# Optimization experiments

Hardware: AMD Instinct MI355X
Metric: run time of the kernel (lower is better)

## Reference

```python
import math
import jax, jax.numpy as jnp
from jax import lax


D_MODEL = 1024
BATCH = 8
SEQ = 2048
DEPTH = 1
DEC_BATCH = 128
DEC_SEQ = 4
PAST_LEN = 16384

D_SSM = D_MODEL
SSM_HEAD_DIM = 64
SSM_HEADS = D_SSM // SSM_HEAD_DIM
SSM_GROUPS = 2
SSM_STATE = 128
SSM_CONV = 4
SSM_CHUNK = 128
D_XBC = D_SSM + 2 * SSM_GROUPS * SSM_STATE
D_POOL = D_MODEL
POOL_WINDOWS = (2, 4, 8, 16)
POOL_GROUPS = len(POOL_WINDOWS)
POOL_GROUP_DIM = D_POOL // POOL_GROUPS
POOL_HIST = max(POOL_WINDOWS) - 1
D_MIX = D_SSM + D_POOL
D_IN_PROJ = D_SSM + D_XBC + SSM_HEADS + D_POOL
N_MEM = 256
MEM_HEADS = 4
MEM_HEAD_DIM = D_MODEL // MEM_HEADS
D_FF = 2816
FFN_CONV = 3
EPS = 1e-6


def rmsnorm(x, g):
    xf = x.astype(jnp.float32)
    y = xf * lax.rsqrt(jnp.mean(xf * xf, axis=-1, keepdims=True) + EPS)
    return (y * g.astype(jnp.float32)).astype(x.dtype)


def gated_group_rmsnorm(y, z, g):
    shp = y.shape
    t = (y * jax.nn.silu(z)).astype(jnp.float32).reshape(shp[:-1] + (SSM_GROUPS, shp[-1] // SSM_GROUPS))
    t = t * lax.rsqrt(jnp.mean(t * t, axis=-1, keepdims=True) + EPS)
    return (t.reshape(shp) * g.astype(jnp.float32)).astype(y.dtype)


def causal_dwconv(prev, x, w, b):
    width = w.shape[0]
    seqlen = x.shape[1]
    ext = jnp.concatenate([prev, x], axis=1)
    y = b + sum(ext[:, k:k + seqlen] * w[k] for k in range(width))
    return y, ext[:, ext.shape[1] - (width - 1):]


def ssd_chunked(x, dt, a, b_in, c_in, h0):
    bsz, seqlen, n_heads, hd = x.shape
    n_groups, n_state = b_in.shape[2], b_in.shape[3]
    rep = n_heads // n_groups
    q = min(SSM_CHUNK, seqlen)
    nc = -(-seqlen // q)
    pad = nc * q - seqlen
    f32 = jnp.float32

    def chunked(t):
        t = jnp.pad(t.astype(f32), [(0, 0), (0, pad)] + [(0, 0)] * (t.ndim - 2))
        return t.reshape((bsz, nc, q) + t.shape[2:])

    xdt = chunked(x * dt[..., None]).reshape(bsz, nc, q, n_groups, rep, hd)
    da = chunked(dt * a).reshape(bsz, nc, q, n_groups, rep)
    bc = chunked(b_in)
    cc = chunked(c_in)
    acs = jnp.cumsum(da, axis=2)
    seg = acs[:, :, :, None] - acs[:, :, None, :]
    causal = jnp.tril(jnp.ones((q, q), dtype=bool))[None, None, :, :, None, None]
    decay = jnp.where(causal, jnp.exp(jnp.where(causal, seg, 0.0)), 0.0)
    cb = jnp.einsum('bclgn,bcsgn->bclsg', cc, bc)
    y_diag = jnp.einsum('bclsg,bclsgr,bcsgrp->bclgrp', cb, decay, xdt)
    decay_end = jnp.exp(acs[:, :, -1:] - acs)
    chunk_states = jnp.einsum('bcsgn,bcsgr,bcsgrp->bcgrpn', bc, decay_end, xdt)
    chunk_decay = jnp.exp(acs[:, :, -1])

    def step(h, inp):
        s, dcy = inp
        return h * dcy[..., None, None] + s, h

    h_init = h0.astype(f32).reshape(bsz, n_groups, rep, hd, n_state)
    h_final, h_prev = lax.scan(step, h_init, (jnp.moveaxis(chunk_states, 1, 0), jnp.moveaxis(chunk_decay, 1, 0)))
    h_prev = jnp.moveaxis(h_prev, 0, 1)
    y_off = jnp.einsum('bclgn,bcgrpn,bclgr->bclgrp', cc, h_prev, jnp.exp(acs))
    y = (y_diag + y_off).reshape(bsz, nc * q, n_heads, hd)[:, :seqlen]
    return y.astype(x.dtype), h_final.reshape(bsz, n_heads, hd, n_state).astype(h0.dtype)


def multiscale_pool(prev, v, start):
    seqlen = v.shape[1]
    ext = jnp.concatenate([prev, v], axis=1)
    cs = jnp.pad(jnp.cumsum(ext.astype(jnp.float32), axis=1), [(0, 0), (1, 0), (0, 0)])
    pos = start + jnp.arange(seqlen)
    e = POOL_HIST + 1
    outs = []
    for gi, w in enumerate(POOL_WINDOWS):
        lo, hi = gi * POOL_GROUP_DIM, (gi + 1) * POOL_GROUP_DIM
        win = cs[:, e:e + seqlen, lo:hi] - cs[:, e - w:e - w + seqlen, lo:hi]
        cnt = jnp.minimum(pos + 1, w).astype(jnp.float32)[None, :, None]
        outs.append(win / cnt)
    pooled = jnp.concatenate(outs, axis=-1) - v.astype(jnp.float32)
    return pooled.astype(v.dtype), ext[:, ext.shape[1] - POOL_HIST:]


def memory_kv(mem, norm_memkv, w_mk, w_mv):
    bsz = mem.shape[0]
    hm = rmsnorm(mem, norm_memkv)
    k = (hm @ w_mk).reshape(bsz, N_MEM, MEM_HEADS, MEM_HEAD_DIM)
    v = (hm @ w_mv).reshape(bsz, N_MEM, MEM_HEADS, MEM_HEAD_DIM)
    return k, v


def hybrid_layer(x, mem_k, mem_v, ssm_h, conv_buf, pool_buf, ffn_buf, start,
                 norm_mix, w_in, ssm_conv_w, ssm_conv_b, ssm_dt_bias, ssm_a_log, ssm_d, ssm_norm,
                 w_pool, pool_scale, w_out, norm_mem, w_mq, w_mo,
                 norm_ffn, w_up, ffn_conv_w, ffn_conv_b, w_down):
    bsz, seqlen, _ = x.shape
    f32 = jnp.float32
    h = rmsnorm(x, norm_mix)
    proj = h @ w_in
    z, xbc, dt_raw, v_pool = jnp.split(proj, [D_SSM, D_SSM + D_XBC, D_SSM + D_XBC + SSM_HEADS], axis=-1)
    xbc, conv_new = causal_dwconv(conv_buf, xbc, ssm_conv_w, ssm_conv_b)
    xbc = jax.nn.silu(xbc)
    xs, b_ssm, c_ssm = jnp.split(xbc, [D_SSM, D_SSM + SSM_GROUPS * SSM_STATE], axis=-1)
    xs = xs.reshape(bsz, seqlen, SSM_HEADS, SSM_HEAD_DIM)
    dt = jax.nn.softplus((dt_raw + ssm_dt_bias).astype(f32))
    a = -jnp.exp(ssm_a_log.astype(f32))
    y, ssm_new = ssd_chunked(xs, dt, a,
                             b_ssm.reshape(bsz, seqlen, SSM_GROUPS, SSM_STATE),
                             c_ssm.reshape(bsz, seqlen, SSM_GROUPS, SSM_STATE), ssm_h)
    y = y + xs * ssm_d[:, None]
    y = gated_group_rmsnorm(y.reshape(bsz, seqlen, D_SSM), z, ssm_norm)
    pooled, pool_new = multiscale_pool(pool_buf, v_pool, start)
    pooled = jnp.einsum('blgc,gcd->blgd', pooled.reshape(bsz, seqlen, POOL_GROUPS, POOL_GROUP_DIM), w_pool)
    pooled = pooled.reshape(bsz, seqlen, D_POOL) * pool_scale
    x = x + jnp.concatenate([y, pooled], axis=-1) @ w_out
    h = rmsnorm(x, norm_mem)
    qm = (h @ w_mq).reshape(bsz, seqlen, MEM_HEADS, MEM_HEAD_DIM)
    s = jnp.einsum('blhd,bmhd->bhlm', qm, mem_k).astype(f32) * (MEM_HEAD_DIM ** -0.5)
    pr = jax.nn.softmax(s, axis=-1).astype(x.dtype)
    o = jnp.einsum('bhlm,bmhd->blhd', pr, mem_v).reshape(bsz, seqlen, D_MODEL)
    x = x + o @ w_mo
    h = rmsnorm(x, norm_ffn)
    u = h @ w_up
    u, ffn_new = causal_dwconv(ffn_buf, u, ffn_conv_w, ffn_conv_b)
    g, val = jnp.split(u, [D_FF], axis=-1)
    x = x + (jax.nn.silu(g) * val) @ w_down
    return x, ssm_new, conv_new, pool_new, ffn_new


def setup_inputs(seed: int = 0) -> dict:
    key = jax.random.key(seed)
    ks = iter(jax.random.split(key, 48))
    f32 = jnp.float32

    def nrm(shape, scale):
        return jax.random.normal(next(ks), shape, f32) * scale

    def gain(shape):
        return 1.0 + nrm(shape, 0.02)

    dt0 = jnp.exp(jax.random.uniform(next(ks), (DEPTH, SSM_HEADS), f32)
                  * (math.log(0.1) - math.log(0.001)) + math.log(0.001))
    dt_bias = dt0 + jnp.log(-jnp.expm1(-dt0))
    a_log = jnp.log(jax.random.uniform(next(ks), (DEPTH, SSM_HEADS), f32, 1.0, 16.0))
    return {
        'x_prompt': nrm((BATCH, SEQ, D_MODEL), 1.0),
        'x_sample': nrm((DEC_BATCH, DEC_SEQ, D_MODEL), 1.0),
        'mem_prompt': nrm((BATCH, N_MEM, D_MODEL), 1.0),
        'state_ssm': nrm((DEPTH, DEC_BATCH, SSM_HEADS, SSM_HEAD_DIM, SSM_STATE), 0.1),
        'state_ssm_conv': nrm((DEPTH, DEC_BATCH, SSM_CONV - 1, D_XBC), 1.0),
        'state_pool': nrm((DEPTH, DEC_BATCH, POOL_HIST, D_POOL), 1.0),
        'state_ffn_conv': nrm((DEPTH, DEC_BATCH, FFN_CONV - 1, 2 * D_FF), 1.0),
        'cache_mem_k': nrm((DEPTH, DEC_BATCH, N_MEM, MEM_HEADS, MEM_HEAD_DIM), 1.0),
        'cache_mem_v': nrm((DEPTH, DEC_BATCH, N_MEM, MEM_HEADS, MEM_HEAD_DIM), 1.0),
        'norm_mix': gain((DEPTH, D_MODEL)),
        'w_in': nrm((DEPTH, D_MODEL, D_IN_PROJ), D_MODEL ** -0.5),
        'ssm_conv_w': nrm((DEPTH, SSM_CONV, D_XBC), 0.5),
        'ssm_conv_b': nrm((DEPTH, D_XBC), 0.02),
        'ssm_dt_bias': dt_bias,
        'ssm_a_log': a_log,
        'ssm_d': 1.0 + nrm((DEPTH, SSM_HEADS), 0.1),
        'ssm_norm': gain((DEPTH, D_SSM)),
        'w_pool': nrm((DEPTH, POOL_GROUPS, POOL_GROUP_DIM, POOL_GROUP_DIM), POOL_GROUP_DIM ** -0.5),
        'pool_scale': 1.0 + nrm((DEPTH, D_POOL), 0.1),
        'w_out': nrm((DEPTH, D_MIX, D_MODEL), D_MIX ** -0.5),
        'norm_mem': gain((DEPTH, D_MODEL)),
        'norm_memkv': gain((DEPTH, D_MODEL)),
        'w_mq': nrm((DEPTH, D_MODEL, D_MODEL), D_MODEL ** -0.5),
        'w_mk': nrm((DEPTH, D_MODEL, D_MODEL), D_MODEL ** -0.5),
        'w_mv': nrm((DEPTH, D_MODEL, D_MODEL), D_MODEL ** -0.5),
        'w_mo': nrm((DEPTH, D_MODEL, D_MODEL), D_MODEL ** -0.5),
        'norm_ffn': gain((DEPTH, D_MODEL)),
        'w_up': nrm((DEPTH, D_MODEL, 2 * D_FF), D_MODEL ** -0.5),
        'ffn_conv_w': nrm((DEPTH, FFN_CONV, 2 * D_FF), 0.5),
        'ffn_conv_b': nrm((DEPTH, 2 * D_FF), 0.02),
        'w_down': nrm((DEPTH, D_FF, D_MODEL), D_FF ** -0.5),
        'final_norm': gain((D_MODEL,)),
    }


def reference(x_prompt, x_sample, mem_prompt, state_ssm, state_ssm_conv, state_pool, state_ffn_conv,
              cache_mem_k, cache_mem_v,
              norm_mix, w_in, ssm_conv_w, ssm_conv_b, ssm_dt_bias, ssm_a_log, ssm_d, ssm_norm,
              w_pool, pool_scale, w_out, norm_mem, norm_memkv, w_mq, w_mk, w_mv, w_mo,
              norm_ffn, w_up, ffn_conv_w, ffn_conv_b, w_down, final_norm):
    layer_params = [norm_mix, w_in, ssm_conv_w, ssm_conv_b, ssm_dt_bias, ssm_a_log, ssm_d, ssm_norm,
                    w_pool, pool_scale, w_out, norm_mem, w_mq, w_mo,
# ... rest of the reference not shown
```

## Files before the change

### kernel.hip

```cpp
#include <hip/hip_runtime.h>
#include <hip/hip_cooperative_groups.h>
#include <cstdio>
namespace cg = cooperative_groups;

typedef unsigned short bf16_t;
typedef short bf16x8 __attribute__((ext_vector_type(8)));
typedef short s16x4 __attribute__((ext_vector_type(4)));
typedef float f32x4 __attribute__((ext_vector_type(4)));
typedef unsigned u32x4 __attribute__((ext_vector_type(4)));
typedef unsigned u32x2 __attribute__((ext_vector_type(2)));
#define LDSB __attribute__((address_space(3)))

constexpr int TP = 16384, TS = 512, TT = TP + TS;
constexpr int NTHR = 512;
constexpr int LDS_BYTES = 139264 + 256;
constexpr float EPS = 1e-6f;
#ifndef PHASE_MASK
#define PHASE_MASK 0xFFFF
#endif
#ifndef REPEAT_MASK
#define REPEAT_MASK 0
#endif
#ifndef PROBE3
#define PROBE3 0
// ... 18 lines not shown
constexpr size_t W_WIN = 0;
constexpr size_t W_WPOOL = W_WIN + (size_t)3584 * 1024 * 2;
constexpr size_t W_WOUT = W_WPOOL + (size_t)4 * 256 * 256 * 2;
constexpr size_t W_WMQ = W_WOUT + (size_t)1024 * 2048 * 2;
constexpr size_t W_WMK = W_WMQ + (size_t)1024 * 1024 * 2;
constexpr size_t W_WMV = W_WMK + (size_t)1024 * 1024 * 2;
constexpr size_t W_WMO = W_WMV + (size_t)1024 * 1024 * 2;
constexpr size_t W_WUP = W_WMO + (size_t)1024 * 1024 * 2;
constexpr size_t W_WDOWN = W_WUP + (size_t)5632 * 1024 * 2;
constexpr size_t W_H = W_WDOWN + (size_t)1024 * 2816 * 2;
constexpr size_t W_HM = W_H + (size_t)TT * 1024 * 2;
constexpr size_t W_KB = W_HM + (size_t)2048 * 1024 * 2;
constexpr size_t W_VT = W_KB + (size_t)2048 * 1024 * 2;
constexpr size_t W_DT = W_VT + (size_t)2048 * 1024 * 2;
constexpr size_t W_XRES = W_DT + (size_t)TT * 16 * 4;
constexpr size_t W_ARENA = W_XRES + (size_t)TT * 1024 * 4;
constexpr size_t W_Z = W_ARENA;
constexpr size_t W_PROJ2 = W_Z + (size_t)TT * 1024 * 2;
constexpr size_t W_XACT = W_PROJ2 + (size_t)TT * 2560 * 2;
constexpr size_t W_POOLED = W_XACT + (size_t)TT * 1536 * 2;
constexpr size_t W_Y = W_POOLED + (size_t)TT * 1024 * 2;
constexpr size_t W_MIX = W_Y + (size_t)TT * 1024 * 2;
constexpr size_t W_END_A = W_MIX + (size_t)TT * 2048 * 2;
constexpr size_t W_Q = W_PROJ2;
constexpr size_t W_P = W_Q + (size_t)TT * 1024 * 2;
constexpr size_t W_O = W_P + (size_t)TP * 1024 * 2;
constexpr size_t W_U = W_ARENA;
constexpr size_t W_ACT = W_U + (size_t)TT * 5632 * 2;
constexpr size_t W_END_C = W_ACT + (size_t)TT * 2816 * 2;
constexpr size_t W_BAR = W_END_A;
constexpr size_t W_SS1 = W_BAR + 16384;
constexpr size_t W_SS2 = W_SS1 + (size_t)TT * 4;
constexpr size_t W_SS3 = W_SS2 + (size_t)TT * 4;
constexpr size_t W_TOTAL = W_SS3 + (size_t)TT * 4;
static_assert(W_O + (size_t)TT * 1024 * 2 <= W_POOLED, "era B overflow");
static_assert(W_END_C <= W_END_A, "era C overflow");

struct Params {
    const float *x_prompt, *x_sample, *mem_prompt, *state_ssm, *state_conv, *state_pool, *state_ffn, *cache_k, *cache_v;
    const float *norm_mix, *w_in, *conv_w, *conv_b, *dt_bias, *a_log, *ssm_d, *ssm_norm, *w_pool, *pool_scale, *w_out;
    const float *norm_mem, *norm_memkv, *w_mq, *w_mk, *w_mv, *w_mo, *norm_ffn, *w_up, *ffn_w, *ffn_b, *w_down, *final_norm;
    float* out;
    char* ws;
    int ph_lo, ph_hi;
};

typedef const __attribute__((address_space(4))) Params* PP;

__device__ __forceinline__ unsigned pk2(float lo, float hi) { unsigned r; asm("v_cvt_pk_bf16_f32 %0, %1, %2" : "=v"(r) : "v"(lo), "v"(hi)); return r; }
__device__ __forceinline__ bf16_t f2bf(float f) { return (bf16_t)(pk2(f, 0.f) & 0xffffu); }
__device__ __forceinline__ float bf2f(bf16_t b) { return __uint_as_float(((unsigned)b) << 16); }
__device__ __forceinline__ float bflo(unsigned u) { return __uint_as_float(u << 16); }
__device__ __forceinline__ float bfhi(unsigned u) { return __uint_as_float(u & 0xffff0000u); }
__device__ __forceinline__ void unpack8(u32x4 v, float (&f)[8]) {
    f[0] = bflo(v.x); f[1] = bfhi(v.x); f[2] = bflo(v.y); f[3] = bfhi(v.y); f[4] = bflo(v.z); f[5] = bfhi(v.z); f[6] = bflo(v.w); f[7] = bfhi(v.w);
}
__device__ __forceinline__ u32x4 pack8(const float (&f)[8]) { u32x4 r; r.x = pk2(f[0], f[1]); r.y = pk2(f[2], f[3]); r.z = pk2(f[4], f[5]); r.w = pk2(f[6], f[7]); return r; }
__device__ __forceinline__ float wave_sum(float v) {
#pragma unroll
    for (int o = 1; o < 64; o <<= 1) v += __shfl_xor(v, o);
    return v;
}
__device__ __forceinline__ float wave_max(float v) {
#pragma unroll
    for (int o = 1; o < 64; o <<= 1) v = fmaxf(v, __shfl_xor(v, o));
    return v;
}
__device__ __forceinline__ float silu_f(float x) { return x / (1.0f + __expf(-x)); }

constexpr int HTB = 128 * 64 * 2;
__device__ __forceinline__ int lds_byte(int r, int c) { const int st = (r >> 4) * 2 + (c >> 5), rr = r & 15, cc = c & 31, ob = rr * 64 + cc * 2; return st * 1024 + (ob ^ (((ob >> 9) & 1) << 5)); }
__device__ __forceinline__ void stage_rc(int b, int& R, int& C) { const int st = b / 1024, sb = b % 1024, swz = sb ^ (((sb >> 9) & 1) << 5); R = (st >> 1) * 16 + swz / 64; C = (st & 1) * 32 + (swz % 64) / 2; }

enum { E_PROJ = 0, E_MEMKV, E_POOL, E_OUT, E_Q, E_QK, E_PV, E_MO, E_UP, E_DOWN };

template <int EK>
__device__ __forceinline__ float epi_apply(PP P, int row, int col, f32x4 v) {
    char* ws = P->ws;
    if constexpr (EK == E_PROJ) {
        u32x2 o; o.x = pk2(v[0], v[1]); o.y = pk2(v[2], v[3]);
        if (col < 1024) *(u32x2*)((bf16_t*)(ws + W_Z) + (size_t)row * 1024 + col) = o;
        else *(u32x2*)((bf16_t*)(ws + W_PROJ2) + (size_t)row * 2560 + (col - 1024)) = o;
    } else if constexpr (EK == E_MEMKV) {
        if (col < 1024) {
            *(f32x4*)(P->out + O_MK + (size_t)row * 1024 + col) = v;
            u32x2 o; o.x = pk2(v[0], v[1]); o.y = pk2(v[2], v[3]);
            *(u32x2*)((bf16_t*)(ws + W_KB) + (size_t)row * 1024 + col) = o;
        } else {
            const int c = col - 1024;
            *(f32x4*)(P->out + O_MV + (size_t)row * 1024 + c) = v;
            const int b = row >> 8, m = row & 255, hh = c >> 8, d = c & 255;
            bf16_t* vt = (bf16_t*)(ws + W_VT) + ((size_t)(b * 4 + hh) * 256 + d) * 256 + m;
#pragma unroll
            for (int j = 0; j < 4; ++j) vt[j * 256] = f2bf(v[j]);
        }
    } else if constexpr (EK == E_POOL) {
        const f32x4 sc = *(const f32x4*)(P->pool_scale + col);
        u32x2 o; o.x = pk2(v[0] * sc[0], v[1] * sc[1]); o.y = pk2(v[2] * sc[2], v[3] * sc[3]);
        *(u32x2*)((bf16_t*)(ws + W_MIX) + (size_t)row * 2048 + 1024 + col) = o;
    } else if constexpr (EK == E_OUT) {
        const float* xin = row < TP ? P->x_prompt + (size_t)row * 1024 : P->x_sample + (size_t)(row - TP) * 1024;
        const f32x4 x = *(const f32x4*)(xin + col) + v;
        u32x2 o; o.x = pk2(x[0], x[1]); o.y = pk2(x[2], x[3]);
        *(u32x2*)((bf16_t*)(ws + W_H) + (size_t)row * 1024 + col) = o;
        return (x[0] * x[0] + x[1] * x[1]) + (x[2] * x[2] + x[3] * x[3]);
    } else if constexpr (EK == E_Q) {
        u32x2 o; o.x = pk2(v[0], v[1]); o.y = pk2(v[2], v[3]);
        *(u32x2*)((bf16_t*)(ws + W_Q) + (size_t)row * 1024 + col) = o;
    } else if constexpr (EK == E_PV) {
        u32x2 o; o.x = pk2(v[0], v[1]); o.y = pk2(v[2], v[3]);
        *(u32x2*)((bf16_t*)(ws + W_O) + (size_t)row * 1024 + col) = o;
    } else if constexpr (EK == E_MO || EK == E_DOWN) {
        u32x2* hp = (u32x2*)((bf16_t*)(ws + W_H) + (size_t)row * 1024 + col);
        const u32x2 hv = *hp;
        const f32x4 x = (f32x4){bflo(hv.x), bfhi(hv.x), bflo(hv.y), bfhi(hv.y)} + v;
        u32x2 o; o.x = pk2(x[0], x[1]); o.y = pk2(x[2], x[3]);
        *hp = o;
        return (x[0] * x[0] + x[1] * x[1]) + (x[2] * x[2] + x[3] * x[3]);
    } else if constexpr (EK == E_UP) {
        u32x2 o; o.x = pk2(v[0], v[1]); o.y = pk2(v[2], v[3]);
        *(u32x2*)((bf16_t*)(ws + W_U) + (size_t)row * 5632 + col) = o;
    }
    return 0.f;
}
template <int EK>
__device__ __forceinline__ float epi_rowscale(PP P, int row) {
    if constexpr (EK == E_Q) return rsqrtf(((const float*)(P->ws + W_SS1))[row] * (1.0f / 1024.0f) + EPS) * 0.0625f;
    else if constexpr (EK == E_UP) return rsqrtf(((const float*)(P->ws + W_SS2))[row] * (1.0f / 1024.0f) + EPS);
    else return 1.0f;
}
__device__ __forceinline__ float epi_apply_rt(PP P, int ekind, int row, int col, f32x4 v) {
    switch (ekind) {
    case E_POOL: return epi_apply<E_POOL>(P, row, col, v);
    case E_OUT: return epi_apply<E_OUT>(P, row, col, v);
    case E_Q: return epi_apply<E_Q>(P, row, col, v * epi_rowscale<E_Q>(P, row));
    case E_MO: return epi_apply<E_MO>(P, row, col, v);
    default: return epi_apply<E_DOWN>(P, row, col, v);
    }
}
template <int EK>
__device__ __forceinline__ void epi_loop(PP P, const f32x4 (&acc)[2][2][4][2], int rbase, int cbase, int fq) {
#pragma unroll
    for (int ai = 0; ai < 2; ++ai)
#pragma unroll
        for (int m = 0; m < 4; ++m) {
            const int row = rbase + ai * 128 + m * 16;
            const float rs = epi_rowscale<EK>(P, row);
            float ss = 0.f;
#pragma unroll
            for (int bj = 0; bj < 2; ++bj)
#pragma unroll
                for (int n = 0; n < 2; ++n) {
                    if constexpr (EK == E_Q || EK == E_UP) ss += epi_apply<EK>(P, row, cbase + bj * 128 + n * 16, acc[ai][bj][m][n] * rs);
                    else ss += epi_apply<EK>(P, row, cbase + bj * 128 + n * 16, acc[ai][bj][m][n]);
                }
            if constexpr (EK == E_OUT || EK == E_MO || EK == E_DOWN) {
                ss += __shfl_xor(ss, 16); ss += __shfl_xor(ss, 32);
                if (fq == 0) unsafeAtomicAdd((float*)(P->ws + (EK == E_OUT ? W_SS1 : EK == E_MO ? W_SS2 : W_SS3)) + row, ss);
            }
        }
}

struct PhaseCfg { const char* A; const char* B; int lda, ldb, K, nbig, nsmall, ncol64, ekind; };
__device__ __forceinline__ PhaseCfg phase_cfg(PP P, int gp) {
    const char* ws = P->ws; PhaseCfg c;
    switch (gp) {
    case 1:  c.A = ws + W_H;      c.B = ws + W_WIN;   c.lda = 1024; c.ldb = 1024; c.K = 1024; c.nbig = 66 * 14 + 64; c.nsmall = 0; c.ncol64 = 56; c.ekind = E_PROJ; break;
    case 3:  c.A = ws + W_POOLED; c.B = ws + W_WPOOL; c.lda = 1024; c.ldb = 256;  c.K = 256;  c.nbig = 256; c.nsmall = 256; c.ncol64 = 16; c.ekind = E_POOL; break;
    case 5:  c.A = ws + W_MIX;    c.B = ws + W_WOUT;  c.lda = 2048; c.ldb = 2048; c.K = 2048; c.nbig = 256; c.nsmall = 256; c.ncol64 = 16; c.ekind = E_OUT; break;
    case 7:  c.A = ws + W_H;      c.B = ws + W_WMQ;   c.lda = 1024; c.ldb = 1024; c.K = 1024; c.nbig = 256; c.nsmall = 256; c.ncol64 = 16; c.ekind = E_Q; break;
    case 8:  c.A = ws + W_Q;      c.B = ws + W_KB;    c.lda = 1024; c.ldb = 1024; c.K = 256;  c.nbig = 256; c.nsmall = 0;   c.ncol64 = 16; c.ekind = E_QK; break;
    case 9:  c.A = ws + W_P;      c.B = ws + W_VT;    c.lda = 1024; c.ldb = 256;  c.K = 256;  c.nbig = 256; c.nsmall = 0;   c.ncol64 = 16; c.ekind = E_PV; break;
    case 10: c.A = ws + W_O;      c.B = ws + W_WMO;   c.lda = 1024; c.ldb = 1024; c.K = 1024; c.nbig = 256; c.nsmall = 256; c.ncol64 = 16; c.ekind = E_MO; break;
    case 12: c.A = ws + W_H;      c.B = ws + W_WUP;   c.lda = 1024; c.ldb = 1024; c.K = 1024; c.nbig = 66 * 22; c.nsmall = 0; c.ncol64 = 88; c.ekind = E_UP; break;
    default: c.A = ws + W_ACT;    c.B = ws + W_WDOWN; c.lda = 2816; c.ldb = 2816; c.K = 2816; c.nbig = 256; c.nsmall = 256; c.ncol64 = 16; c.ekind = E_DOWN; break;
    }
    return c;
}
struct UnitD { const char* A; const char* B; int row0, col0, ekind; };
__device__ __forceinline__ void map_unit(int L, int nM, int nN, int& pm, int& pn) {
    const int nwg = nM * nN, q = nwg >> 3, r = nwg & 7, xcd = L & 7, off = L >> 3;
    const int wgid = (xcd < r ? xcd * (q + 1) : r * (q + 1) + (xcd - r) * q) + off;
    const int nig = 8 * nN, gid = wgid / nig, fm = gid * 8, gsz = (nM - fm) < 8 ? (nM - fm) : 8;
    const int w = wgid - gid * nig;
    pm = fm + w % gsz; pn = w / gsz;
}
__device__ __forceinline__ UnitD unit_decode(PP P, const PhaseCfg& c, int gp, int L) {
    UnitD d; d.ekind = c.ekind;
    int pm, pn;
    switch (gp) {
    case 1:
        if (L < 924) { map_unit(L, 66, 14, pm, pn); d.A = c.A + (size_t)pm * 256 * 2048; d.B = c.B + (size_t)pn * 256 * 2048; }
        else { map_unit(L - 924, 8, 8, pm, pn); d.A = P->ws + W_HM + (size_t)pm * 256 * 2048; d.B = P->ws + W_WMK + (size_t)pn * 256 * 2048; d.ekind = E_MEMKV; }
        break;
    case 3: map_unit(L, 64, 4, pm, pn); d.A = c.A + (size_t)pm * 256 * 2048 + pn * 512; d.B = c.B + (size_t)pn * 131072; break;
    case 8: map_unit(L, 64, 4, pm, pn); d.A = c.A + (size_t)pm * 256 * 2048 + pn * 512; d.B = c.B + (size_t)(pm >> 3) * 256 * 2048 + pn * 512; break;
    case 9: map_unit(L, 64, 4, pm, pn); d.A = c.A + (size_t)pm * 256 * 2048 + pn * 512; d.B = c.B + (size_t)((pm >> 3) * 4 + pn) * 131072; break;
    case 12: map_unit(L, 66, 22, pm, pn); d.A = c.A + (size_t)pm * 256 * 2048; d.B = c.B + (size_t)pn * 256 * 2048; break;
    default: map_unit(L, 64, 4, pm, pn); d.A = c.A + (size_t)pm * 256 * c.lda * 2; d.B = c.B + (size_t)pn * 256 * c.ldb * 2; break;
    }
// ... 136 lines not shown
                    if (fq == 0) reds[(ai * 128 + wr * 64 + m * 16 + fr) * 4 + wc] = s;
                }
            __syncthreads();
#pragma unroll
            for (int ai = 0; ai < 2; ++ai)
#pragma unroll
                for (int m = 0; m < 4; ++m) {
                    const int rl = ai * 128 + wr * 64 + m * 16 + fr;
                    const f32x4 r = *(const f32x4*)(reds + rl * 4);
                    const float inv = 1.0f / ((r[0] + r[1]) + (r[2] + r[3]));
                    bf16_t* prow = (bf16_t*)(P->ws + W_P) + (size_t)(cur.row0 + rl) * 1024 + cur.col0;
#pragma unroll
                    for (int bj = 0; bj < 2; ++bj)
#pragma unroll
                        for (int n = 0; n < 2; ++n) {
                            const f32x4 v = acc[ai][bj][m][n];
                            u32x2 o; o.x = pk2(v[0] * inv, v[1] * inv); o.y = pk2(v[2] * inv, v[3] * inv);
                            *(u32x2*)(prow + bj * 128 + wc * 32 + n * 16 + fq * 4) = o;
                        }
                }
            __syncthreads();
        }
        u += nblk;
    }
#undef G_SA
#undef G_SB
#undef G_STAGE
#undef G_LDA
#undef G_LDB
#undef G_MMA
    const int rot = cfg.nbig % nblk;
    for (int s0 = (lb - rot + nblk) % nblk; s0 < cfg.nsmall; s0 += nblk) {
        const int pr = s0 / cfg.ncol64, pc = s0 % cfg.ncol64;
        const int row0 = TP + pr * 32, col0 = pc * 64;
        const bf16_t* Ab = (const bf16_t*)cfg.A + (size_t)row0 * cfg.lda;
        const bf16_t* Bb;
        if (gp == 3) { const int g = pc >> 2; Ab += g * 256; Bb = (const bf16_t*)cfg.B + (size_t)g * 65536 + (size_t)(col0 - g * 256) * 256; }
        else Bb = (const bf16_t*)cfg.B + (size_t)col0 * cfg.ldb;
        const int kw = K >> 3, nks = kw >> 5;
        f32x4 acc[2][4];
#pragma unroll
        for (int mi = 0; mi < 2; ++mi)
#pragma unroll
            for (int ni = 0; ni < 4; ++ni) acc[mi][ni] = (f32x4){0.f, 0.f, 0.f, 0.f};
        const bf16_t* ap = Ab + (size_t)fr * cfg.lda + wid * kw + fq * 8;
        const bf16_t* bp = Bb + (size_t)fr * cfg.ldb + wid * kw + fq * 8;
        for (int ks0 = 0; ks0 < nks; ks0 += 4) {
            bf16x8 a[4][2], b[4][4];
#pragma unroll
            for (int q = 0; q < 4; ++q) {
                const bool ok = ks0 + q < nks;
#pragma unroll
                for (int mi = 0; mi < 2; ++mi) { bf16x8 z = {0, 0, 0, 0, 0, 0, 0, 0}; if (ok) z = *(const bf16x8*)(ap + (size_t)mi * 16 * cfg.lda + (ks0 + q) * 32); a[q][mi] = z; }
#pragma unroll
                for (int ni = 0; ni < 4; ++ni) { bf16x8 z = {0, 0, 0, 0, 0, 0, 0, 0}; if (ok) z = *(const bf16x8*)(bp + (size_t)ni * 16 * cfg.ldb + (ks0 + q) * 32); b[q][ni] = z; }
            }
#pragma unroll
            for (int q = 0; q < 4; ++q)
#pragma unroll
                for (int mi = 0; mi < 2; ++mi)
#pragma unroll
                    for (int ni = 0; ni < 4; ++ni) acc[mi][ni] = __builtin_amdgcn_mfma_f32_16x16x32_bf16(b[q][ni], a[q][mi], acc[mi][ni], 0, 0, 0);
        }
        float* red = (float*)shm_g;
#pragma unroll
        for (int mi = 0; mi < 2; ++mi)
#pragma unroll
            for (int ni = 0; ni < 4; ++ni) *(f32x4*)(red + wid * 2048 + (mi * 16 + fr) * 64 + ni * 16 + fq * 4) = acc[mi][ni];
        __syncthreads();
        {
            const int r = tid >> 4, c = (tid & 15) * 4;
            f32x4 v = *(const f32x4*)(red + r * 64 + c);
#pragma unroll
            for (int w = 1; w < 8; ++w) v += *(const f32x4*)(red + w * 2048 + r * 64 + c);
            float ss = epi_apply_rt(P, cfg.ekind, row0 + r, col0 + c, v);
            if (cfg.ekind == E_OUT || cfg.ekind == E_MO || cfg.ekind == E_DOWN) {
                ss += __shfl_xor(ss, 1); ss += __shfl_xor(ss, 2); ss += __shfl_xor(ss, 4); ss += __shfl_xor(ss, 8);
                if ((tid & 15) == 0) unsafeAtomicAdd((float*)(P->ws + (cfg.ekind == E_OUT ? W_SS1 : cfg.ekind == E_MO ? W_SS2 : W_SS3)) + row0 + r, ss);
            }
        }
        __syncthreads();
    }
}

struct TrDesc { const float* src; bf16_t* dst; const float* gain; int ld_src, ld_dst, k0, n0s, n0d; };
__device__ __forceinline__ TrDesc tr_decode(PP P, int i) {
    char* ws = P->ws; TrDesc d; d.gain = nullptr;
    if (i < 896) { const int kt = i / 56, ntl = i % 56; d.n0d = ntl * 64; d.n0s = d.n0d < 2560 ? d.n0d : d.n0d + 16; d.src = P->w_in; d.ld_src = 3600; d.dst = (bf16_t*)(ws + W_WIN); d.ld_dst = 1024; d.k0 = kt * 64; return d; }
    i -= 896;
    if (i < 64) { const int g = i >> 4, kt = (i >> 2) & 3, ntl = i & 3; d.src = P->w_pool + (size_t)g * 65536; d.ld_src = 256; d.dst = (bf16_t*)(ws + W_WPOOL) + (size_t)g * 65536; d.ld_dst = 256; d.k0 = kt * 64; d.n0s = d.n0d = ntl * 64; return d; }
    i -= 64;
    if (i < 512) { const int kt = i >> 4, ntl = i & 15; d.src = P->w_out; d.ld_src = 1024; d.dst = (bf16_t*)(ws + W_WOUT); d.ld_dst = 2048; d.k0 = kt * 64; d.n0s = d.n0d = ntl * 64; return d; }
    i -= 512;
    if (i < 1024) { const int wsel = i >> 8, r = i & 255, kt = r >> 4, ntl = r & 15;
        d.src = wsel == 0 ? P->w_mq : wsel == 1 ? P->w_mk : wsel == 2 ? P->w_mv : P->w_mo;
        d.dst = (bf16_t*)(ws + (wsel == 0 ? W_WMQ : wsel == 1 ? W_WMK : wsel == 2 ? W_WMV : W_WMO));
        d.gain = wsel == 0 ? P->norm_mem : nullptr; d.ld_src = 1024; d.ld_dst = 1024; d.k0 = kt * 64; d.n0s = d.n0d = ntl * 64; return d; }
    i -= 1024;
    if (i < 1408) { const int kt = i / 88, ntl = i % 88; d.src = P->w_up; d.ld_src = 5632; d.dst = (bf16_t*)(ws + W_WUP); d.ld_dst = 1024; d.gain = P->norm_ffn; d.k0 = kt * 64; d.n0s = d.n0d = ntl * 64; return d; }
    i -= 1408;
    { const int kt = i >> 4, ntl = i & 15; d.src = P->w_down; d.ld_src = 1024; d.dst = (bf16_t*)(ws + W_WDOWN); d.ld_dst = 2816; d.k0 = kt * 64; d.n0s = d.n0d = ntl * 64; return d; }
}

__device__ __forceinline__ void phase_prep(PP P, char* shm, int blk, int nblk, const int tid) {
    const int wid = tid >> 6, lane = tid & 63;
    float* tiles = (float*)shm;
    float* wdt = (float*)(shm + 69632);
    for (int i = blk * NTHR + tid; i < 3 * TT; i += nblk * NTHR) ((float*)(P->ws + W_SS1))[i] = 0.f;
    for (int i = tid; i < 1024 * 16; i += NTHR) { const int k = i >> 4, hd = i & 15; wdt[hd * 1024 + k] = P->w_in[(size_t)k * 3600 + 2560 + hd]; }
    __syncthreads();
    char* ws = P->ws;
    constexpr int NGRP = (TT + 2048) / 32;
    for (int it = blk; it < NGRP; it += nblk) {
        const int rbase = it * 32 + wid * 4;
        const bool ismem = rbase >= TT;
        f32x4 xv[4][4];
#pragma unroll
        for (int r = 0; r < 4; ++r) {
            const int row = (ismem ? rbase - TT : rbase) + r;
            const float* xr = ismem ? P->mem_prompt + (size_t)row * 1024 : (row < TP ? P->x_prompt + (size_t)row * 1024 : P->x_sample + (size_t)(row - TP) * 1024);
#pragma unroll
            for (int j = 0; j < 4; ++j) xv[r][j] = __builtin_nontemporal_load((const f32x4*)(xr + j * 256 + lane * 4));
        }
        const float* gg = ismem ? P->norm_memkv : P->norm_mix;
#pragma unroll
        for (int r = 0; r < 4; ++r) {
            const int row = (ismem ? rbase - TT : rbase) + r;
            bf16_t* orow = (bf16_t*)(ws + (ismem ? W_HM : W_H)) + (size_t)row * 1024;
            float ss = 0.f;
#pragma unroll
            for (int j = 0; j < 4; ++j) ss += xv[r][j][0] * xv[r][j][0] + xv[r][j][1] * xv[r][j][1] + xv[r][j][2] * xv[r][j][2] + xv[r][j][3] * xv[r][j][3];
            ss = wave_sum(ss);
            const float rstd = rsqrtf(ss * (1.0f / 1024.0f) + EPS);
#pragma unroll
            for (int j = 0; j < 4; ++j) { const f32x4 g4 = *(const f32x4*)(gg + j * 256 + lane * 4); xv[r][j] = xv[r][j] * rstd * g4;
                u32x2 o; o.x = pk2(xv[r][j][0], xv[r][j][1]); o.y = pk2(xv[r][j][2], xv[r][j][3]); *(u32x2*)(orow + j * 256 + lane * 4) = o; }
            if (!ismem) {
                float mine = 0.f;
#pragma unroll
                for (int hd = 0; hd < 16; ++hd) {
                    float acc = 0.f;
#pragma unroll
                    for (int j = 0; j < 4; ++j) { const f32x4 w4 = *(const f32x4*)(wdt + hd * 1024 + j * 256 + lane * 4); acc += xv[r][j][0] * w4[0] + xv[r][j][1] * w4[1] + xv[r][j][2] * w4[2] + xv[r][j][3] * w4[3]; }
                    acc = wave_sum(acc);
                    if (lane == hd) mine = acc;
                }
                if (lane < 16) { const float x = mine + P->dt_bias[lane]; const float ey = __expf(-fabsf(x)); const float l1p = ey < 0.03f ? ey * (1.0f - ey * (0.5f - ey * (0.33333333f - 0.25f * ey))) : __logf(1.0f + ey); const float sp = fmaxf(x, 0.f) + l1p; ((float*)(ws + W_DT))[(size_t)row * 16 + lane] = sp; }
            }
        }
    }
    __syncthreads();
    const int kr = tid >> 4, nc = (tid & 15) * 4, tn = tid >> 3, tk8 = (tid & 7) * 8;
    for (int it = blk; it < 4608; it += 4 * nblk) {
        f32x4 v[4][2];
#pragma unroll
        for (int q = 0; q < 4; ++q) {
            const int i = it + q * nblk;
            if (i < 4608) { const TrDesc d = tr_decode(P, i);
#pragma unroll
                for (int h = 0; h < 2; ++h) { const int k = kr + h * 32; f32x4 t = __builtin_nontemporal_load((const f32x4*)(d.src + (size_t)(d.k0 + k) * d.ld_src + d.n0s + nc)); if (d.gain) t *= d.gain[d.k0 + k]; v[q][h] = t; } }
        }
#pragma unroll
        for (int q = 0; q < 4; ++q) {
            if (it + q * nblk < 4608) { float* tile = tiles + q * (64 * 65);
#pragma unroll
                for (int h = 0; h < 2; ++h) { const int k = kr + h * 32; tile[k * 65 + nc + 0] = v[q][h][0]; tile[k * 65 + nc + 1] = v[q][h][1]; tile[k * 65 + nc + 2] = v[q][h][2]; tile[k * 65 + nc + 3] = v[q][h][3]; } }
        }
        __syncthreads();
#pragma unroll
        for (int q = 0; q < 4; ++q) {
            const int i = it + q * nblk;
            if (i < 4608) { const TrDesc d = tr_decode(P, i); const float* tile = tiles + q * (64 * 65); float f[8];
#pragma unroll
                for (int e2 = 0; e2 < 8; ++e2) f[e2] = tile[(tk8 + e2) * 65 + tn];
                *(u32x4*)(d.dst + (size_t)(d.n0d + tn) * d.ld_dst + d.k0 + tk8) = pack8(f); }
        }
        __syncthreads();
    }
}

__device__ __forceinline__ u32x4 ld8(const bf16_t* p) { return *(const u32x4*)p; }

__device__ __forceinline__ void phase_convpool(PP P, int gtid, int nthreads) {
    char* ws = P->ws;
    const bf16_t* proj2 = (const bf16_t*)(ws + W_PROJ2);
    bf16_t* xact = (bf16_t*)(ws + W_XACT);
    bf16_t* pooled = (bf16_t*)(ws + W_POOLED);
    for (int idx = gtid; idx < 1152 * 320; idx += nthreads) {
        const int run = idx / 320, cg = idx % 320;
        const bool samp = run >= 1024;
        int t0, len, bidx, tl0;
        if (!samp) { t0 = run * 16; len = 16; bidx = t0 >> 11; tl0 = t0 & 2047; } else { bidx = run - 1024; t0 = TP + bidx * 4; len = 4; tl0 = 0; }
        if (cg < 192) {
            const int c0 = cg * 8;
            float w0[8], w1[8], w2[8], w3[8], bs[8], h0[8], h1[8], h2[8];
#pragma unroll
            for (int e = 0; e < 8; ++e) { w0[e] = P->conv_w[c0 + e]; w1[e] = P->conv_w[1536 + c0 + e]; w2[e] = P->conv_w[3072 + c0 + e]; w3[e] = P->conv_w[4608 + c0 + e]; bs[e] = P->conv_b[c0 + e]; }
            if (samp) {
#pragma unroll
                for (int e = 0; e < 8; ++e) { h0[e] = P->state_conv[(size_t)(bidx * 3 + 0) * 1536 + c0 + e]; h1[e] = P->state_conv[(size_t)(bidx * 3 + 1) * 1536 + c0 + e]; h2[e] = P->state_conv[(size_t)(bidx * 3 + 2) * 1536 + c0 + e]; }
            } else if (tl0 > 0) {
                unpack8(ld8(proj2 + (size_t)(t0 - 3) * 2560 + c0), h0); unpack8(ld8(proj2 + (size_t)(t0 - 2) * 2560 + c0), h1); unpack8(ld8(proj2 + (size_t)(t0 - 1) * 2560 + c0), h2);
            } else {
#pragma unroll
                for (int e = 0; e < 8; ++e) { h0[e] = 0.f; h1[e] = 0.f; h2[e] = 0.f; }
// ... 19 lines not shown
                }
            }
        } else {
            const int c0 = (cg - 192) * 8; const int win = 2 << (c0 >> 8);
            const bf16_t* vp = proj2 + 1536 + c0;
            const float* prev = P->state_pool + (size_t)bidx * 15 * 1024 + c0;
            float sum[8];
#pragma unroll
            for (int e = 0; e < 8; ++e) sum[e] = 0.f;
            if (samp) {
                for (int jj = 1; jj < win; ++jj) {
#pragma unroll
                    for (int e = 0; e < 8; ++e) sum[e] += prev[(size_t)(15 - jj) * 1024 + e]; }
                float* o = P->out + O_POOLS + (size_t)bidx * 15 * 1024 + c0;
                for (int i = 0; i < 11; ++i) {
#pragma unroll
                    for (int e = 0; e < 8; ++e) o[(size_t)i * 1024 + e] = prev[(size_t)(i + 4) * 1024 + e]; }
            } else if (tl0 > 0) {
                for (int jj = 1; jj < win; ++jj) { float v[8]; unpack8(ld8(vp + (size_t)(t0 - jj) * 2560), v);
#pragma unroll
                    for (int e = 0; e < 8; ++e) sum[e] += v[e]; }
            }
            u32x4 rp[16];
#pragma unroll
            for (int j = 0; j < 16; ++j) { if (j < len) rp[j] = ld8(vp + (size_t)(t0 + j) * 2560); }
#pragma unroll
            for (int j = 0; j < 16; ++j) {
                if (j >= len) continue;
                float v[8], o8[8]; unpack8(rp[j], v);
                const int tl = tl0 + j;
                const float inv = 1.0f / (float)(samp ? win : (tl + 1 < win ? tl + 1 : win));
#pragma unroll
                for (int e = 0; e < 8; ++e) { sum[e] += v[e]; o8[e] = sum[e] * inv - v[e]; }
                *(u32x4*)(pooled + (size_t)(t0 + j) * 1024 + c0) = pack8(o8);
                const int to = j - win + 1;
                if (samp) {
                    if (to >= 0) { float q[8]; unpack8(ld8(vp + (size_t)(t0 + to) * 2560), q);
#pragma unroll
                        for (int e = 0; e < 8; ++e) sum[e] -= q[e]; }
                    else {
#pragma unroll
                        for (int e = 0; e < 8; ++e) sum[e] -= prev[(size_t)(15 + to) * 1024 + e]; }
                    float* o = P->out + O_POOLS + (size_t)(bidx * 15 + 11 + j) * 1024 + c0;
#pragma unroll
                    for (int e = 0; e < 8; ++e) o[e] = v[e];
                } else {
                    if (tl0 + to >= 0) { float q[8]; unpack8(ld8(vp + (size_t)(t0 + to) * 2560), q);
#pragma unroll
                        for (int e = 0; e < 8; ++e) sum[e] -= q[e]; }
                    if (tl >= 2033) { float* o = P->out + O_POOLP + (size_t)(bidx * 15 + tl - 2033) * 1024 + c0;
#pragma unroll
                        for (int e = 0; e < 8; ++e) o[e] = v[e]; }
                }
            }
        }
    }
}

constexpr int CS_STR = 136;
constexpr int X_STR = 40;
__device__ __forceinline__ s16x4 tr_read(const bf16_t* p) { return __builtin_bit_cast(s16x4, __builtin_amdgcn_ds_read_tr16_b64_v4i16((LDSB s16x4*)p)); }

#define LDS_BARRIER() asm volatile("s_waitcnt lgkmcnt(0)\n\ts_barrier" ::: "memory")
__device__ __forceinline__ void ssd_prompt(PP P, int item, char* shm, const int tid) {
    const int w = tid >> 6, lane = tid & 63, fr = lane & 15, fq = lane >> 4;
    const int b = item >> 5, hd = (item >> 1) & 15, ph = item & 1, g = hd >> 3;
    const float a = -expf(P->a_log[hd]);
// ... 463 lines not shown
        const int gtid = blk * NTHR + tid, nthreads = nblk * NTHR;
        const int gw = blk * 8 + (tid >> 6), nw = nblk * 8;
        switch (ph) {
#if PHASE_MASK & 1
        case 0: phase_prep(P, shm, blk, nblk, tid); break;
#endif
#if PHASE_MASK & 4
        case 2: phase_convpool(P, gtid, nthreads); break;
#endif
#if PHASE_MASK & 8
        case 3:
            if (blk & 1) { int it = blk; for (; it + nblk < 2048; it += 2 * nblk) ssd_sample<2>(P, it, nblk, tid); for (; it < 2048; it += nblk) ssd_sample<1>(P, it, nblk, tid); }
            for (int it = blk; it < 256; it += nblk) ssd_prompt(P, it, shm, tid);
            if (!(blk & 1)) { int it = blk; for (; it + nblk < 2048; it += 2 * nblk) ssd_sample<2>(P, it, nblk, tid); for (; it < 2048; it += nblk) ssd_sample<1>(P, it, nblk, tid); }
            break;
#endif
#if PHASE_MASK & 16
        case 4: phase_gatednorm(P, gw, nw, tid); break;
#endif
#if PHASE_MASK & 64
        case 6: phase_norm(P, P->norm_mem, false, gw, nw, tid); break;
        case 11: phase_norm(P, P->norm_ffn, false, gw, nw, tid); break;
        case 15: phase_norm(P, P->final_norm, true, gw, nw, tid); break;
#endif
#if PHASE_MASK & 8192
        case 13: phase_ffnconv(P, gtid, nthreads); break;
#endif
        default: break;
        }
#if PHASE_MASK & 256
        if (ph == 8 && (blk & 1)) { for (int it = blk; it < 512; it += nblk) attn_sample(P, it, shm, tid); __syncthreads(); }
#endif
#if PHASE_MASK & 2
        if (ph == 1 || ph == 3 || ph == 5 || ph == 7 || ph == 8 || ph == 9 || ph == 10 || ph == 12 || ph == 14) gemm_phase(P, ph, shm, lb, blk, nblk, tid);
#endif
#if PHASE_MASK & 256
        if (ph == 9 && !(blk & 1)) { for (int it = blk; it < 512; it += nblk) attn_sample(P, it, shm, tid); }
#endif
        }
        if (ph + 1 < Pin.ph_hi && ph != 8) xcd_barrier((unsigned*)(Pin.ws + W_BAR), bst, threadIdx.x);
        if (ph == 8) { asm volatile("s_waitcnt vmcnt(0)" ::: "memory"); __syncthreads(); }
        if (EXTRA_SYNCS && ph == 0) { for (int i = 0; i < EXTRA_SYNCS; ++i) xcd_barrier((unsigned*)(Pin.ws + W_BAR), bst, threadIdx.x); }
    }
}

extern "C" void kernel_launch(void* const* d_in, const int* in_sizes, int n_in, void* d_out, int out_size, void* d_ws, size_t ws_size, hipStream_t stream) {
    static int grid_blocks = 0;
    if (!grid_blocks) {
        int dev = 0, cus = 0, per_cu = 0;
        hipGetDevice(&dev);
        hipDeviceGetAttribute(&cus, hipDeviceAttributeMultiprocessorCount, dev);
        hipFuncSetAttribute((const void*)hybrid_fwd, hipFuncAttributeMaxDynamicSharedMemorySize, LDS_BYTES);
        hipOccupancyMaxActiveBlocksPerMultiprocessor(&per_cu, hybrid_fwd, NTHR, LDS_BYTES);
        if (per_cu < 1) per_cu = 1;
        grid_blocks = cus * 1;
        grid_blocks &= ~7;
        if (grid_blocks < 8) grid_blocks = 8;
    }
    Params p{};
    const float* const* in = (const float* const*)d_in;
    p.x_prompt = in[0]; p.x_sample = in[1]; p.mem_prompt = in[2]; p.state_ssm = in[3]; p.state_conv = in[4]; p.state_pool = in[5]; p.state_ffn = in[6];
    p.cache_k = in[7]; p.cache_v = in[8]; p.norm_mix = in[9]; p.w_in = in[10]; p.conv_w = in[11]; p.conv_b = in[12]; p.dt_bias = in[13]; p.a_log = in[14];
    p.ssm_d = in[15]; p.ssm_norm = in[16]; p.w_pool = in[17]; p.pool_scale = in[18]; p.w_out = in[19]; p.norm_mem = in[20]; p.norm_memkv = in[21];
    p.w_mq = in[22]; p.w_mk = in[23]; p.w_mv = in[24]; p.w_mo = in[25]; p.norm_ffn = in[26]; p.w_up = in[27]; p.ffn_w = in[28]; p.ffn_b = in[29];
    p.w_down = in[30]; p.final_norm = in[31];
    p.out = (float*)d_out; p.ws = (char*)d_ws; p.ph_lo = 0; p.ph_hi = 16;
    hipMemsetAsync((char*)d_ws + W_BAR, 0, 16384, stream);
// ... 5 lines not shown
```

Baseline: 1.262 ms.

## Fold pooling projection into output projection weights, removing the pool GEMM phase

The pooling-head linear projection (w_pool with pool_scale) is folded algebraically into the lower half of W_out. Small GEMM tiles in phase 1 compute W_pool·W_out_lo into the W_out workspace, and pooled activations are written straight into the mix buffer. This removes the per-token pool GEMM over all 16896 rows and its phase (3), at the cost of a small weight-product GEMM per call and extra bf16 rounding of the fused weights.

```diff
diff --git a/kernel.hip b/kernel.hip
--- a/kernel.hip
+++ b/kernel.hip
@@ -74,7 +74,8 @@
 constexpr size_t W_SS1 = W_BAR + 16384;
 constexpr size_t W_SS2 = W_SS1 + (size_t)TT * 4;
 constexpr size_t W_SS3 = W_SS2 + (size_t)TT * 4;
-constexpr size_t W_TOTAL = W_SS3 + (size_t)TT * 4;
+constexpr size_t W_WLO = W_SS3 + (size_t)TT * 4;
+constexpr size_t W_TOTAL = W_WLO + (size_t)1024 * 1024 * 2;
 static_assert(W_O + (size_t)TT * 1024 * 2 <= W_POOLED, "era B overflow");
 static_assert(W_END_C <= W_END_A, "era C overflow");
 
@@ -114,7 +115,7 @@
 __device__ __forceinline__ int lds_byte(int r, int c) { const int st = (r >> 4) * 2 + (c >> 5), rr = r & 15, cc = c & 31, ob = rr * 64 + cc * 2; return st * 1024 + (ob ^ (((ob >> 9) & 1) << 5)); }
 __device__ __forceinline__ void stage_rc(int b, int& R, int& C) { const int st = b / 1024, sb = b % 1024, swz = sb ^ (((sb >> 9) & 1) << 5); R = (st >> 1) * 16 + swz / 64; C = (st & 1) * 32 + (swz % 64) / 2; }
 
-enum { E_PROJ = 0, E_MEMKV, E_POOL, E_OUT, E_Q, E_QK, E_PV, E_MO, E_UP, E_DOWN };
+enum { E_PROJ = 0, E_MEMKV, E_POOL, E_OUT, E_Q, E_QK, E_PV, E_MO, E_UP, E_DOWN, E_FOLD };
 
 template <int EK>
 __device__ __forceinline__ float epi_apply(PP P, int row, int col, f32x4 v) {
@@ -173,7 +174,7 @@
 }
 __device__ __forceinline__ float epi_apply_rt(PP P, int ekind, int row, int col, f32x4 v) {
     switch (ekind) {
-    case E_POOL: return epi_apply<E_POOL>(P, row, col, v);
+    case E_FOLD: { u32x2 o; o.x = pk2(v[0], v[1]); o.y = pk2(v[2], v[3]); *(u32x2*)((bf16_t*)(P->ws + W_WOUT) + (size_t)row * 2048 + 1024 + col) = o; return 0.f; }
     case E_OUT: return epi_apply<E_OUT>(P, row, col, v);
     case E_Q: return epi_apply<E_Q>(P, row, col, v * epi_rowscale<E_Q>(P, row));
     case E_MO: return epi_apply<E_MO>(P, row, col, v);
@@ -207,7 +208,7 @@
 __device__ __forceinline__ PhaseCfg phase_cfg(PP P, int gp) {
     const char* ws = P->ws; PhaseCfg c;
     switch (gp) {
-    case 1:  c.A = ws + W_H;      c.B = ws + W_WIN;   c.lda = 1024; c.ldb = 1024; c.K = 1024; c.nbig = 66 * 14 + 64; c.nsmall = 0; c.ncol64 = 56; c.ekind = E_PROJ; break;
+    case 1:  c.A = ws + W_H;      c.B = ws + W_WIN;   c.lda = 1024; c.ldb = 1024; c.K = 1024; c.nbig = 66 * 14 + 64; c.nsmall = 512; c.ncol64 = 16; c.ekind = E_PROJ; break;
     case 3:  c.A = ws + W_POOLED; c.B = ws + W_WPOOL; c.lda = 1024; c.ldb = 256;  c.K = 256;  c.nbig = 256; c.nsmall = 256; c.ncol64 = 16; c.ekind = E_POOL; break;
     case 5:  c.A = ws + W_MIX;    c.B = ws + W_WOUT;  c.lda = 2048; c.ldb = 2048; c.K = 2048; c.nbig = 256; c.nsmall = 256; c.ncol64 = 16; c.ekind = E_OUT; break;
     case 7:  c.A = ws + W_H;      c.B = ws + W_WMQ;   c.lda = 1024; c.ldb = 1024; c.K = 1024; c.nbig = 256; c.nsmall = 256; c.ncol64 = 16; c.ekind = E_Q; break;
@@ -410,28 +411,30 @@
     const int rot = cfg.nbig % nblk;
     for (int s0 = (lb - rot + nblk) % nblk; s0 < cfg.nsmall; s0 += nblk) {
         const int pr = s0 / cfg.ncol64, pc = s0 % cfg.ncol64;
-        const int row0 = TP + pr * 32, col0 = pc * 64;
-        const bf16_t* Ab = (const bf16_t*)cfg.A + (size_t)row0 * cfg.lda;
-        const bf16_t* Bb;
-        if (gp == 3) { const int g = pc >> 2; Ab += g * 256; Bb = (const bf16_t*)cfg.B + (size_t)g * 65536 + (size_t)(col0 - g * 256) * 256; }
-        else Bb = (const bf16_t*)cfg.B + (size_t)col0 * cfg.ldb;
-        const int kw = K >> 3, nks = kw >> 5;
+        const int row0 = (gp == 1 ? 0 : TP) + pr * 32, col0 = pc * 64;
+        int lda_s = cfg.lda, ldb_s = cfg.ldb, K_s = K, ek_s = cfg.ekind;
+        const bf16_t* Ab; const bf16_t* Bb;
+        if (gp == 1) {
+            const int g = pc >> 2; lda_s = 1024; ldb_s = 256; K_s = 256; ek_s = E_FOLD;
+            Ab = (const bf16_t*)(P->ws + W_WLO) + (size_t)row0 * 1024 + g * 256; Bb = (const bf16_t*)(P->ws + W_WPOOL) + (size_t)g * 65536 + (size_t)(col0 - g * 256) * 256;
+        } else { Ab = (const bf16_t*)cfg.A + (size_t)row0 * cfg.lda; Bb = (const bf16_t*)cfg.B + (size_t)col0 * cfg.ldb; }
+        const int kw = K_s >> 3, nks = kw >> 5;
         f32x4 acc[2][4];
 #pragma unroll
         for (int mi = 0; mi < 2; ++mi)
 #pragma unroll
             for (int ni = 0; ni < 4; ++ni) acc[mi][ni] = (f32x4){0.f, 0.f, 0.f, 0.f};
-        const bf16_t* ap = Ab + (size_t)fr * cfg.lda + wid * kw + fq * 8;
-        const bf16_t* bp = Bb + (size_t)fr * cfg.ldb + wid * kw + fq * 8;
+        const bf16_t* ap = Ab + (size_t)fr * lda_s + wid * kw + fq * 8;
+        const bf16_t* bp = Bb + (size_t)fr * ldb_s + wid * kw + fq * 8;
         for (int ks0 = 0; ks0 < nks; ks0 += 4) {
             bf16x8 a[4][2], b[4][4];
 #pragma unroll
             for (int q = 0; q < 4; ++q) {
                 const bool ok = ks0 + q < nks;
 #pragma unroll
-                for (int mi = 0; mi < 2; ++mi) { bf16x8 z = {0, 0, 0, 0, 0, 0, 0, 0}; if (ok) z = *(const bf16x8*)(ap + (size_t)mi * 16 * cfg.lda + (ks0 + q) * 32); a[q][mi] = z; }
-#pragma unroll
-                for (int ni = 0; ni < 4; ++ni) { bf16x8 z = {0, 0, 0, 0, 0, 0, 0, 0}; if (ok) z = *(const bf16x8*)(bp + (size_t)ni * 16 * cfg.ldb + (ks0 + q) * 32); b[q][ni] = z; }
+                for (int mi = 0; mi < 2; ++mi) { bf16x8 z = {0, 0, 0, 0, 0, 0, 0, 0}; if (ok) z = *(const bf16x8*)(ap + (size_t)mi * 16 * lda_s + (ks0 + q) * 32); a[q][mi] = z; }
+#pragma unroll
+                for (int ni = 0; ni < 4; ++ni) { bf16x8 z = {0, 0, 0, 0, 0, 0, 0, 0}; if (ok) z = *(const bf16x8*)(bp + (size_t)ni * 16 * ldb_s + (ks0 + q) * 32); b[q][ni] = z; }
             }
 #pragma unroll
             for (int q = 0; q < 4; ++q)
@@ -451,7 +454,7 @@
             f32x4 v = *(const f32x4*)(red + r * 64 + c);
 #pragma unroll
             for (int w = 1; w < 8; ++w) v += *(const f32x4*)(red + w * 2048 + r * 64 + c);
-            float ss = epi_apply_rt(P, cfg.ekind, row0 + r, col0 + c, v);
+            float ss = epi_apply_rt(P, ek_s, row0 + r, col0 + c, v);
             if (cfg.ekind == E_OUT || cfg.ekind == E_MO || cfg.ekind == E_DOWN) {
                 ss += __shfl_xor(ss, 1); ss += __shfl_xor(ss, 2); ss += __shfl_xor(ss, 4); ss += __shfl_xor(ss, 8);
                 if ((tid & 15) == 0) unsafeAtomicAdd((float*)(P->ws + (cfg.ekind == E_OUT ? W_SS1 : cfg.ekind == E_MO ? W_SS2 : W_SS3)) + row0 + r, ss);
@@ -466,9 +469,10 @@
     char* ws = P->ws; TrDesc d; d.gain = nullptr;
     if (i < 896) { const int kt = i / 56, ntl = i % 56; d.n0d = ntl * 64; d.n0s = d.n0d < 2560 ? d.n0d : d.n0d + 16; d.src = P->w_in; d.ld_src = 3600; d.dst = (bf16_t*)(ws + W_WIN); d.ld_dst = 1024; d.k0 = kt * 64; return d; }
     i -= 896;
-    if (i < 64) { const int g = i >> 4, kt = (i >> 2) & 3, ntl = i & 3; d.src = P->w_pool + (size_t)g * 65536; d.ld_src = 256; d.dst = (bf16_t*)(ws + W_WPOOL) + (size_t)g * 65536; d.ld_dst = 256; d.k0 = kt * 64; d.n0s = d.n0d = ntl * 64; return d; }
-    i -= 64;
-    if (i < 512) { const int kt = i >> 4, ntl = i & 15; d.src = P->w_out; d.ld_src = 1024; d.dst = (bf16_t*)(ws + W_WOUT); d.ld_dst = 2048; d.k0 = kt * 64; d.n0s = d.n0d = ntl * 64; return d; }
+    if (i < 512) { const int kt = i >> 4, ntl = i & 15; d.ld_src = 1024; d.n0s = d.n0d = ntl * 64;
+        if (kt < 16) { d.src = P->w_out; d.dst = (bf16_t*)(ws + W_WOUT); d.ld_dst = 2048; d.k0 = kt * 64; }
+        else { d.src = P->w_out + (size_t)1024 * 1024; d.dst = (bf16_t*)(ws + W_WLO); d.ld_dst = 1024; d.k0 = (kt - 16) * 64; }
+        return d; }
     i -= 512;
     if (i < 1024) { const int wsel = i >> 8, r = i & 255, kt = r >> 4, ntl = r & 15;
         d.src = wsel == 0 ? P->w_mq : wsel == 1 ? P->w_mk : wsel == 2 ? P->w_mv : P->w_mo;
@@ -485,6 +489,11 @@
     float* tiles = (float*)shm;
     float* wdt = (float*)(shm + 69632);
     for (int i = blk * NTHR + tid; i < 3 * TT; i += nblk * NTHR) ((float*)(P->ws + W_SS1))[i] = 0.f;
+    for (int i = (blk * NTHR + tid) * 4; i < 4 * 65536; i += nblk * NTHR * 4) {
+        const f32x4 wv = *(const f32x4*)(P->w_pool + i), sv = *(const f32x4*)(P->pool_scale + (i >> 16) * 256 + (i & 255));
+        u32x2 o; o.x = pk2(wv[0] * sv[0], wv[1] * sv[1]); o.y = pk2(wv[2] * sv[2], wv[3] * sv[3]);
+        *(u32x2*)((bf16_t*)(P->ws + W_WPOOL) + i) = o;
+    }
     for (int i = tid; i < 1024 * 16; i += NTHR) { const int k = i >> 4, hd = i & 15; wdt[hd * 1024 + k] = P->w_in[(size_t)k * 3600 + 2560 + hd]; }
     __syncthreads();
     char* ws = P->ws;
@@ -529,18 +538,18 @@
     }
     __syncthreads();
     const int kr = tid >> 4, nc = (tid & 15) * 4, tn = tid >> 3, tk8 = (tid & 7) * 8;
-    for (int it = blk; it < 4608; it += 4 * nblk) {
+    for (int it = blk; it < 4544; it += 4 * nblk) {
         f32x4 v[4][2];
 #pragma unroll
         for (int q = 0; q < 4; ++q) {
             const int i = it + q * nblk;
-            if (i < 4608) { const TrDesc d = tr_decode(P, i);
+            if (i < 4544) { const TrDesc d = tr_decode(P, i);
 #pragma unroll
                 for (int h = 0; h < 2; ++h) { const int k = kr + h * 32; f32x4 t = __builtin_nontemporal_load((const f32x4*)(d.src + (size_t)(d.k0 + k) * d.ld_src + d.n0s + nc)); if (d.gain) t *= d.gain[d.k0 + k]; v[q][h] = t; } }
         }
 #pragma unroll
         for (int q = 0; q < 4; ++q) {
-            if (it + q * nblk < 4608) { float* tile = tiles + q * (64 * 65);
+            if (it + q * nblk < 4544) { float* tile = tiles + q * (64 * 65);
 #pragma unroll
                 for (int h = 0; h < 2; ++h) { const int k = kr + h * 32; tile[k * 65 + nc + 0] = v[q][h][0]; tile[k * 65 + nc + 1] = v[q][h][1]; tile[k * 65 + nc + 2] = v[q][h][2]; tile[k * 65 + nc + 3] = v[q][h][3]; } }
         }
@@ -548,7 +557,7 @@
 #pragma unroll
         for (int q = 0; q < 4; ++q) {
             const int i = it + q * nblk;
-            if (i < 4608) { const TrDesc d = tr_decode(P, i); const float* tile = tiles + q * (64 * 65); float f[8];
+            if (i < 4544) { const TrDesc d = tr_decode(P, i); const float* tile = tiles + q * (64 * 65); float f[8];
 #pragma unroll
                 for (int e2 = 0; e2 < 8; ++e2) f[e2] = tile[(tk8 + e2) * 65 + tn];
                 *(u32x4*)(d.dst + (size_t)(d.n0d + tn) * d.ld_dst + d.k0 + tk8) = pack8(f); }
@@ -634,7 +643,7 @@
                 const float inv = 1.0f / (float)(samp ? win : (tl + 1 < win ? tl + 1 : win));
 #pragma unroll
                 for (int e = 0; e < 8; ++e) { sum[e] += v[e]; o8[e] = sum[e] * inv - v[e]; }
-                *(u32x4*)(pooled + (size_t)(t0 + j) * 1024 + c0) = pack8(o8);
+                *(u32x4*)((bf16_t*)(ws + W_MIX) + (size_t)(t0 + j) * 2048 + 1024 + c0) = pack8(o8);
                 const int to = j - win + 1;
                 if (samp) {
                     if (to >= 0) { float q[8]; unpack8(ld8(vp + (size_t)(t0 + to) * 2560), q);
@@ -1164,7 +1173,7 @@
         if (ph == 8 && (blk & 1)) { for (int it = blk; it < 512; it += nblk) attn_sample(P, it, shm, tid); __syncthreads(); }
 #endif
 #if PHASE_MASK & 2
-        if (ph == 1 || ph == 3 || ph == 5 || ph == 7 || ph == 8 || ph == 9 || ph == 10 || ph == 12 || ph == 14) gemm_phase(P, ph, shm, lb, blk, nblk, tid);
+        if (ph == 1 || ph == 5 || ph == 7 || ph == 8 || ph == 9 || ph == 10 || ph == 12 || ph == 14) gemm_phase(P, ph, shm, lb, blk, nblk, tid);
 #endif
 #if PHASE_MASK & 256
         if (ph == 9 && !(blk & 1)) { for (int it = blk; it < 512; it += nblk) attn_sample(P, it, shm, tid); }
```

New measurement: 1.232 ms. 2.4% less time.
